# Performance work log

Hardware: AMD Instinct MI355X
Metric: run time of the kernel (lower is better)

## Reference

```python
"""Hybrid macaron decoder layer (Hymba-style parallel head groups).

Per layer:
  x = x + 1/2 * SwiGLU_1(RMSNorm(x))
  h = RMSNorm(x); [A | B] = split(h @ W_in)
      A: dilated sliding-window softmax attention with ALiBi, LongNet mixture of
         (window, dilation) = (128,1), (512,4), (2048,16), merged by softmax denominators
      B: chunked gated DeltaNet with short causal conv on q/k/v, per-head decay,
         output gated RMSNorm
  x = x + W_out @ concat(A_out, B_out)
  x = x + 1/2 * SwiGLU_2(RMSNorm(x))
final RMSNorm.

Inputs: x (BATCH, SEQ, D_MODEL) float32; per-layer weights stacked on a leading DEPTH axis.
Output: (BATCH, SEQ, D_MODEL).
"""
import jax
import jax.numpy as jnp
from jax import lax
import numpy as np

D_MODEL = 1024
BATCH = 4
SEQ = 4096
DEPTH = 1

ATTN_HEADS = 8
ATTN_HEAD_DIM = 64
ATTN_WIDTH = ATTN_HEADS * ATTN_HEAD_DIM
DILATED_PATTERNS = ((128, 1), (512, 4), (2048, 16))
ATTN_BLOCK = 128
DN_HEADS = 4
DN_HEAD_DIM = 128
DN_WIDTH = DN_HEADS * DN_HEAD_DIM
DN_CHUNK = 64
CONV_WIDTH = 4
MIX_WIDTH = ATTN_WIDTH + DN_WIDTH
IN_SECTIONS = (ATTN_WIDTH, ATTN_WIDTH, ATTN_WIDTH, DN_WIDTH, DN_WIDTH, DN_WIDTH, DN_HEADS, DN_HEADS, DN_WIDTH)
IN_COLS = sum(IN_SECTIONS)
D_FF = 2816
NORM_EPS = 1e-6
L2_EPS = 1e-6
INIT_NOISE = 0.02


def rms_norm(x, gain):
    xf = x.astype(jnp.float32)
    y = xf * lax.rsqrt(jnp.mean(xf * xf, axis=-1, keepdims=True) + NORM_EPS)
    return (y * gain.astype(jnp.float32)).astype(x.dtype)


def swiglu(h, w_gate, w_up, w_down):
    return (jax.nn.silu(h @ w_gate) * (h @ w_up)) @ w_down


def alibi_slopes(n_heads):
    return jnp.asarray(np.array([2.0 ** (-8.0 * (i + 1) / n_heads) for i in range(n_heads)], dtype=np.float32))


def dilated_window_attention(q, k, v, slopes, window, dilation):
    """Causal dilated sliding window: query t attends to t - j*dilation, j = 0..window/dilation.

    q, k, v: (B, S, H, Dh) float32. Keys are gathered by stride: the sequence is split into
    `dilation` residue classes, inside each a plain banded window of window/dilation steps.
    Returns normalised output (B,S,H,Dh), row max (B,S,H), softmax denominator (B,S,H).
    """
    B, S, H, Dh = q.shape
    L = S // dilation
    W = window // dilation
    nb = -(-L // ATTN_BLOCK)
    Lp = nb * ATTN_BLOCK

    def residues(t):
        return t.reshape(B, L, dilation, H, Dh).transpose(0, 2, 3, 1, 4).reshape(B * dilation, H, L, Dh)

    qr = jnp.pad(residues(q), ((0, 0), (0, 0), (0, Lp - L), (0, 0))).reshape(B * dilation, H, nb, ATTN_BLOCK, Dh)

    def band(t):
        t = jnp.pad(residues(t), ((0, 0), (0, 0), (ATTN_BLOCK, Lp - L), (0, 0)))
        t = t.reshape(B * dilation, H, nb + 1, ATTN_BLOCK, Dh)
        return jnp.concatenate([t[:, :, :-1], t[:, :, 1:]], axis=3)

    kb, vb = band(k), band(v)
    s = jnp.einsum('zhnqd,zhnkd->zhnqk', qr, kb) * (Dh ** -0.5)
    qi = jnp.arange(ATTN_BLOCK)[:, None]
    kj = jnp.arange(2 * ATTN_BLOCK)[None, :]
    steps = qi + ATTN_BLOCK - kj
    key_idx = jnp.arange(nb)[:, None, None] * ATTN_BLOCK + kj - ATTN_BLOCK
    valid = (steps >= 0) & (steps <= W) & (key_idx >= 0)
    bias = -slopes[:, None, None, None] * (steps * dilation).astype(jnp.float32)
    s = jnp.where(valid, s + bias, -jnp.inf)
    m = jnp.max(s, axis=-1)
    p = jnp.exp(s - m[..., None])
    l = jnp.sum(p, axis=-1)
    o = jnp.einsum('zhnqk,zhnkd->zhnqd', p, vb) / l[..., None]

    def back(t):
        extra = t.shape[4:]
        t = t.reshape(B, dilation, H, Lp, *extra)[:, :, :, :L]
        perm = (0, 3, 1, 2) + tuple(range(4, 4 + len(extra)))
        return t.transpose(perm).reshape(B, S, H, *extra)

    return back(o), back(m), back(l)


def dilated_attention(q, k, v):
    """LongNet mixture of dilations: outputs weighted by their softmax denominators."""
    slopes = alibi_slopes(q.shape[2])
    outs, maxes, denoms = [], [], []
    for window, dilation in DILATED_PATTERNS:
        o, m, l = dilated_window_attention(q, k, v, slopes, window, dilation)
        outs.append(o)
        maxes.append(m)
        denoms.append(l)
    m_all = jnp.stack(maxes)
    wts = jnp.stack(denoms) * jnp.exp(m_all - jnp.max(m_all, axis=0, keepdims=True))
    return jnp.einsum('pbsh,pbshd->bshd', wts, jnp.stack(outs)) / jnp.sum(wts, axis=0)[..., None]


def gated_delta_rule(q, k, v, beta, g):
    """Chunked gated delta rule, S_t = a_t S_{t-1}(I - b_t k_t k_t^T) + b_t v_t k_t^T, o_t = S_t q_t.

    q, k: (B,S,H,Dk) unit-norm; v: (B,S,H,Dv); beta, g: (B,S,H), g = log a_t <= 0. All float32.
    """
    B, S, H, Dk = q.shape
    Dv = v.shape[-1]
    C = DN_CHUNK
    N = S // C

    def chunks(t):
        return jnp.moveaxis(t.reshape(B, N, C, H, *t.shape[3:]), 3, 1)

    q = chunks(q) * (Dk ** -0.5)
    k, v, beta = chunks(k), chunks(v), chunks(beta)
    g = jnp.cumsum(chunks(g), axis=-1)
    causal = jnp.tril(jnp.ones((C, C), dtype=bool))
    strict = jnp.tril(jnp.ones((C, C), dtype=bool), k=-1)
    decay = jnp.exp(jnp.where(causal, g[..., :, None] - g[..., None, :], -jnp.inf))
    k_beta = k * beta[..., None]
    a_mat = jnp.where(strict, jnp.einsum('bhnck,bhnjk->bhncj', k_beta, k) * decay, 0.0)
    eye = jnp.eye(C, dtype=q.dtype)
    rhs = jnp.concatenate([v * beta[..., None], k_beta * jnp.exp(g)[..., None]], axis=-1)
    sol = lax.linalg.triangular_solve(eye + a_mat, rhs, left_side=True, lower=True)
    u, w = sol[..., :Dv], sol[..., Dv:]
    attn_intra = jnp.where(causal, jnp.einsum('bhnck,bhnjk->bhncj', q, k) * decay, 0.0)

    def step(state, xs):
        q_n, k_n, u_n, w_n, g_n, a_n = xs
        v_new = u_n - jnp.einsum('bhck,bhkv->bhcv', w_n, state)
        o_n = (jnp.einsum('bhck,bhkv->bhcv', q_n * jnp.exp(g_n)[..., None], state)
               + jnp.einsum('bhcj,bhjv->bhcv', a_n, v_new))
        g_last = g_n[..., -1]
        k_dec = k_n * jnp.exp(g_last[..., None] - g_n)[..., None]
        state = state * jnp.exp(g_last)[..., None, None] + jnp.einsum('bhck,bhcv->bhkv', k_dec, v_new)
        return state, o_n

    xs = tuple(jnp.moveaxis(t, 2, 0) for t in (q, k, u, w, g, attn_intra))
    state0 = jnp.zeros((B, H, Dk, Dv), q.dtype)
    _, o = lax.scan(step, state0, xs)
    return o.transpose(1, 0, 3, 2, 4).reshape(B, S, H, Dv)


def hybrid_mixer(h, w_in, conv_w, a_log, dt_bias, dn_norm, w_out):
    """h: (B,S,D) normalised input -> (B,S,D) mixed output."""
    B, S, _ = h.shape
    f32 = jnp.float32
    split_points = np.cumsum(IN_SECTIONS)[:-1].tolist()
    aq, ak, av, dq, dk, dv, beta_raw, decay_raw, gate = jnp.split(h @ w_in, split_points, axis=-1)

    def attn_heads(t):
        return t.reshape(B, S, ATTN_HEADS, ATTN_HEAD_DIM).astype(f32)

    attn = dilated_attention(attn_heads(aq), attn_heads(ak), attn_heads(av))
    attn = attn.reshape(B, S, ATTN_WIDTH).astype(h.dtype)

    qkv = jnp.concatenate([dq, dk, dv], axis=-1)
    qkv_pad = jnp.pad(qkv, ((0, 0), (CONV_WIDTH - 1, 0), (0, 0)))
    conv = qkv_pad[:, 0:S] * conv_w[0]
    for j in range(1, CONV_WIDTH):
        conv = conv + qkv_pad[:, j:j + S] * conv_w[j]
    dq, dk, dv = jnp.split(jax.nn.silu(conv).astype(f32), 3, axis=-1)

    def dn_heads(t):
        return t.reshape(B, S, DN_HEADS, DN_HEAD_DIM)

    def l2n(t):
        return t * lax.rsqrt(jnp.sum(t * t, axis=-1, keepdims=True) + L2_EPS)

    beta = jax.nn.sigmoid(beta_raw.astype(f32))
    g = -jnp.exp(a_log.astype(f32)) * jax.nn.softplus(decay_raw.astype(f32) + dt_bias.astype(f32))
    o = gated_delta_rule(l2n(dn_heads(dq)), l2n(dn_heads(dk)), dn_heads(dv), beta, g)
    o = (o * lax.rsqrt(jnp.mean(o * o, axis=-1, keepdims=True) + NORM_EPS) * dn_norm.astype(f32)
         * jax.nn.silu(dn_heads(gate.astype(f32))))
    dn = o.reshape(B, S, DN_WIDTH).astype(h.dtype)

    return jnp.concatenate([attn, dn], axis=-1) @ w_out


def setup_inputs(seed: int = 0) -> dict:
    key = jax.random.key(seed)
    ks = jax.random.split(key, 17)
    f32 = jnp.float32
    L = DEPTH

    def normal(k, shape, scale):
        return jax.random.normal(k, shape, f32) * scale

    def gain(k, shape):
        return 1.0 + INIT_NOISE * jax.random.normal(k, shape, f32)

    dt = jnp.exp(jax.random.uniform(ks[9], (L, DN_HEADS), f32, float(np.log(1e-3)), float(np.log(1e-1))))
    return {
        "x": normal(ks[0], (BATCH, SEQ, D_MODEL), 1.0),
        "norm_ffn1": gain(ks[1], (L, D_MODEL)),
        "ffn1_gate": normal(ks[2], (L, D_MODEL, D_FF), D_MODEL ** -0.5),
        "ffn1_up": normal(ks[3], (L, D_MODEL, D_FF), D_MODEL ** -0.5),
        "ffn1_down": normal(ks[4], (L, D_FF, D_MODEL), D_FF ** -0.5),
        "norm_mix": gain(ks[5], (L, D_MODEL)),
        "w_in": normal(ks[6], (L, D_MODEL, IN_COLS), D_MODEL ** -0.5),
        "conv_w": normal(ks[7], (L, CONV_WIDTH, 3 * DN_WIDTH), CONV_WIDTH ** -0.5),
        "a_log": jnp.log(jax.random.uniform(ks[8], (L, DN_HEADS), f32, 1.0, 16.0)),
        "dt_bias": dt + jnp.log(-jnp.expm1(-dt)),
        "dn_norm": gain(ks[10], (L, DN_HEAD_DIM)),
        "w_out": normal(ks[11], (L, MIX_WIDTH, D_MODEL), MIX_WIDTH ** -0.5),
        "norm_ffn2": gain(ks[12], (L, D_MODEL)),
        "ffn2_gate": normal(ks[13], (L, D_MODEL, D_FF), D_MODEL ** -0.5),
        "ffn2_up": normal(ks[14], (L, D_MODEL, D_FF), D_MODEL ** -0.5),
        "ffn2_down": normal(ks[15], (L, D_FF, D_MODEL), D_FF ** -0.5),
        "norm_final": gain(ks[16], (D_MODEL,)),
    }


def reference(x, norm_ffn1, ffn1_gate, ffn1_up, ffn1_down, norm_mix, w_in, conv_w, a_log, dt_bias,
              dn_norm, w_out, norm_ffn2, ffn2_gate, ffn2_up, ffn2_down, norm_final):
    for i in range(DEPTH):
        x = x + 0.5 * swiglu(rms_norm(x, norm_ffn1[i]), ffn1_gate[i], ffn1_up[i], ffn1_down[i])
        x = x + hybrid_mixer(rms_norm(x, norm_mix[i]), w_in[i], conv_w[i], a_log[i], dt_bias[i],
                             dn_norm[i], w_out[i])
        x = x + 0.5 * swiglu(rms_norm(x, norm_ffn2[i]), ffn2_gate[i], ffn2_up[i], ffn2_down[i])
    return rms_norm(x, norm_final)
```

## Files before the change

kernel.hip:

```cpp
#include <hip/hip_runtime.h>
#include <hip/hip_cooperative_groups.h>
#include <cstdio>
#include <cstdint>
namespace cg = cooperative_groups;
namespace pg8 {
#define PG8_LAS __attribute__((address_space(3)))
typedef unsigned short bf16_t;
typedef short bf16x8 __attribute__((ext_vector_type(8)));
typedef float f32x4 __attribute__((ext_vector_type(4)));
typedef unsigned u32x4 __attribute__((ext_vector_type(4)));
constexpr int BM = 256, BK = 64, HALF = 128, HTB = HALF * BK * 2  , STAGE_BYTES = 8 * HTB, NXCD = 8, WGM = 8;

__host__ __device__ __forceinline__ int lds_byte(int r, int c) { const int st = (r >> 4) * 2 + (c >> 5), rr = r & 15, cc = c & 31, ob = rr * 64 + cc * 2; return st * 1024 + (ob ^ (((ob >> 9) & 1) << 5)); }
__host__ __device__ __forceinline__ void stage_rc(int b, int& R, int& C) { const int st = b / 1024, sb = b % 1024, swz = sb ^ (((sb >> 9) & 1) << 5); R = (st >> 1) * 16 + swz / 64; C = (st & 1) * 32 + (swz % 64) / 2; }
__host__ __device__ __forceinline__ int perm32(int rho) { const int n = rho >> 4, i = rho & 15; return 8 * (i >> 2) + 4 * n + (i & 3); }

struct Unit { int pm, pn; };
struct Gemm { const bf16_t* A; const bf16_t* Bt; int M, N, K; };

struct StaticOrder {
    int nM, nN, nwg, G, c;
    __host__ __device__ void init(int M, int N, int G_, int c_) { nM = M / BM; nN = N / BM; nwg = nM * nN; G = G_; c = c_; }
    __host__ __device__ bool next(int i, Unit& u) const {
        const long L = (long)i * G + c; if (L >= nwg) return false;
// ... 17 lines not shown
#pragma unroll
            for (int m = 0; m < 4; ++m) { bf16_t* rowp = O + (size_t)(row0 + ai * HALF + m * 16) * ldc + col0;
                const f32x4 g0 = acc[ai][0][m][0], g1 = acc[ai][0][m][1], u0 = acc[ai][1][m][0], u1 = acc[ai][1][m][1];
                u32x4 w;
                w.x = cvt_pk_bf16(silu_f(g0[0]) * u0[0], silu_f(g0[1]) * u0[1]); w.y = cvt_pk_bf16(silu_f(g0[2]) * u0[2], silu_f(g0[3]) * u0[3]);
                w.z = cvt_pk_bf16(silu_f(g1[0]) * u1[0], silu_f(g1[1]) * u1[1]); w.w = cvt_pk_bf16(silu_f(g1[2]) * u1[2], silu_f(g1[3]) * u1[3]);
                *(u32x4*)rowp = w; }
    }
};
struct EpiRes {
    static constexpr bool PERM = false, AFTER_DRAIN = false;
    const float* base; float* out; int ldc; float scale;
    __device__ __forceinline__ void operator()(const f32x4 (&acc)[2][2][4][2], const Unit& u, int wr, int wc, int fr, int fq) const {
        const int row0 = u.pm * BM + wr * 64 + fr; const int col0 = u.pn * BM + wc * 32 + 4 * fq;
#pragma unroll
        for (int ai = 0; ai < 2; ++ai)
#pragma unroll
            for (int m = 0; m < 4; ++m) { const size_t off = (size_t)(row0 + ai * HALF + m * 16) * ldc + col0;
#pragma unroll
                for (int bj = 0; bj < 2; ++bj)
#pragma unroll
                    for (int n = 0; n < 2; ++n) { const f32x4 b = *(const f32x4*)(base + off + bj * HALF + n * 16); *(f32x4*)(out + off + bj * HALF + n * 16) = b + acc[ai][bj][m][n] * scale; }
                asm volatile("" ::: "memory"); }
    }
};
struct EpiStoreBf16 {
    static constexpr bool PERM = true, AFTER_DRAIN = false;
    bf16_t* O; int ldc;
    __device__ __forceinline__ void operator()(const f32x4 (&acc)[2][2][4][2], const Unit& u, int wr, int wc, int fr, int fq) const {
        const int row0 = u.pm * BM + wr * 64 + fr; const int col0 = u.pn * BM + wc * 32 + 8 * fq;
#pragma unroll
        for (int ai = 0; ai < 2; ++ai)
#pragma unroll
            for (int m = 0; m < 4; ++m) { bf16_t* rowp = O + (size_t)(row0 + ai * HALF + m * 16) * ldc + col0;
#pragma unroll
                for (int bj = 0; bj < 2; ++bj) { const f32x4 v0 = acc[ai][bj][m][0], v1 = acc[ai][bj][m][1]; u32x4 w;
                    w.x = cvt_pk_bf16(v0[0], v0[1]); w.y = cvt_pk_bf16(v0[2], v0[3]); w.z = cvt_pk_bf16(v1[0], v1[1]); w.w = cvt_pk_bf16(v1[2], v1[3]);
                    *(u32x4*)(rowp + bj * HALF) = w; } }
    }
};
template <class Epi, class Sched, bool ALIGN_EPI = false, bool SP2 = false>
__device__ __forceinline__ void gemm_phase(PG8_LAS unsigned char* lds, const Gemm g, const Sched& S, const Epi& E) {
    const int tid = threadIdx.x, wid = __builtin_amdgcn_readfirstlane(tid >> 6), lane = tid & 63, wr = wid >> 2, wc = wid & 3, fr = lane & 15, fq = lane >> 4;
    const int K = g.K, nt = K / BK;
    unsigned voffA[2], voffB[2];
#pragma unroll
// ... 97 lines not shown
    PG8_WAIT_V(0);
    if constexpr (!ALIGN_EPI) { if (wr == 0) PG8_BAR; }
    PG8_BAR;
    if constexpr (Epi::AFTER_DRAIN) { E.fused(acc, cur, wr, wc, fr, fq, lds, wid, lane); S.done(cur); }
#undef PG8_SA
#undef PG8_SB
#undef PG8_STAGE
#undef PG8_LDA
#undef PG8_LDB
#undef PG8_MMA
#undef PG8_WAIT_V
#undef PG8_WAIT_L
#undef PG8_BAR
#undef PG8_SCHED
}
}
constexpr int M = 16384, D = 1024, FF = 2816, NGU = 5632, NIN = 3584, SEQ = 4096;
constexpr int WIN_COLS = 3592;
constexpr size_t MiB = 1u << 20;
constexpr size_t WS_CTL = 0, CTL_BYTES = 65536;
constexpr size_t WS_WIN = 1 * MiB, WS_WOUT = 8 * MiB, WS_WGU2 = 10 * MiB, WS_WD2 = 21 * MiB;
constexpr size_t WS_XN = 27 * MiB;
constexpr size_t WS_ACT = 59 * MiB;
constexpr size_t WS_BD = 171 * MiB;
constexpr size_t WS_EG = 172 * MiB;
constexpr size_t WS_DN = 184 * MiB;
constexpr size_t WS_WGU1 = 184 * MiB, WS_WD1 = 195 * MiB;
constexpr size_t WS_QG = WS_DN, WS_KD = WS_DN + 16 * MiB, WS_U = WS_DN + 32 * MiB, WS_W = WS_DN + 48 * MiB, WS_A = WS_DN + 64 * MiB;
constexpr size_t WS_END = 256 * MiB;
constexpr int LDS_BYTES = 147456;
constexpr int NWAVES = 8;

#define GAS __attribute__((address_space(1)))
#define LAS __attribute__((address_space(3)))
typedef unsigned short bf16;
typedef unsigned v4u __attribute__((ext_vector_type(4)));
typedef unsigned v2u __attribute__((ext_vector_type(2)));
typedef float f32x4 __attribute__((ext_vector_type(4)));
typedef float f32x2 __attribute__((ext_vector_type(2)));
#define LDS_WAIT() asm volatile("s_waitcnt lgkmcnt(0)" ::: "memory")
__device__ __forceinline__ unsigned f2bf(float f) { unsigned u = __builtin_bit_cast(unsigned, f); return (u + 0x7fffu + ((u >> 16) & 1u)) >> 16; }
__device__ __forceinline__ unsigned pk2(float lo, float hi) { return f2bf(lo) | (f2bf(hi) << 16); }
__device__ __forceinline__ float bflo(unsigned u) { return __uint_as_float(u << 16); }
__device__ __forceinline__ float bfhi(unsigned u) { return __uint_as_float(u & 0xffff0000u); }
__device__ __forceinline__ float bf2f(bf16 v) { return __uint_as_float(((unsigned)v) << 16); }
__device__ __forceinline__ float wave_sum(float v) {
// ... 48 lines not shown
#pragma unroll
    for (int j = 0; j < 4; ++j) { v2u w; w.x = pk2(v[j].x, v[j].y); w.y = pk2(v[j].z, v[j].w); o8[64 * j] = w; }
}

__device__ __forceinline__ int kperm(int x) { return 8 * ((x & 15) >> 2) + 4 * (x >> 4) + (x & 3); }
typedef short bf16x8 __attribute__((ext_vector_type(8)));
typedef __bf16 bf16x2_t __attribute__((ext_vector_type(2)));
__device__ __forceinline__ unsigned cvtpk(float lo, float hi) { f32x2 v = {lo, hi}; bf16x2_t b = __builtin_convertvector(v, bf16x2_t); return __builtin_bit_cast(unsigned, b); }
constexpr int PQ = 0, PK = 17408, PVB = 34816, PKB = 53248, PAS = 71680, PTS = 88320, PMS = 104960, PTB = 121600, PGC = 130816;
__device__ __forceinline__ void dn_prep_item(const Args& a, LAS unsigned char* L8, int ch, int tid, int lane, int wave) {
    unsigned char* ws = a.ws;
    const bf16* PROJ = (const bf16*)(ws + WS_ACT);
    const float* BD = (const float*)(ws + WS_BD);
    const float* conv_w = a.in[7]; const float* a_log = a.in[8]; const float* dt_bias = a.in[9];
    const int bh = ch >> 6, n = ch & 63, b = bh >> 2, h = bh & 3;
    const int tok0 = b * SEQ + n * 64;
    LAS float* As = (LAS float*)(L8 + PAS); LAS float* Ts = (LAS float*)(L8 + PTS); LAS float* Ms = (LAS float*)(L8 + PMS);
    LAS float* gcs = (LAS float*)(L8 + PGC); LAS float* bts = gcs + 64;
    const int jl = lane & 15, kq = lane >> 4;
    unsigned raw[11][3];
#pragma unroll
    for (int i = 0; i < 11; ++i) { const int s = n * 64 + wave * 8 - 3 + i;
#pragma unroll
        for (int sec = 0; sec < 3; ++sec) raw[i][sec] = (s >= 0) ? *(const unsigned*)(PROJ + (size_t)(tok0 + wave * 8 - 3 + i) * NIN + 1536 + sec * 512 + h * 128 + 2 * lane) : 0u; }
    if (wave == 0) {
        const int tok = tok0 + lane;
        const float braw = BD[(size_t)tok * 8 + h], draw = BD[(size_t)tok * 8 + 4 + h] + dt_bias[h];
        const float sp = fmaxf(draw, 0.f) + log1pf(__expf(-fabsf(draw)));
        float g = -expf(a_log[h]) * sp;
#pragma unroll
        for (int o = 1; o < 64; o <<= 1) { const float t = __shfl_up(g, o); if (lane >= o) g += t; }
        gcs[lane] = g; bts[lane] = 1.0f / (1.0f + __expf(-braw));
        if (lane == 63) ((float*)(ws + WS_EG))[ch] = expf(g);
    }
    for (int i = tid; i < 64 * 65; i += 512) Ts[i] = 0.f;
    __syncthreads();
    {
        float cw[3][4][2];
#pragma unroll
        for (int sec = 0; sec < 3; ++sec)
#pragma unroll
            for (int j = 0; j < 4; ++j) { const f32x2 w = *(const f32x2*)(conv_w + j * 1536 + sec * 512 + h * 128 + 2 * lane); cw[sec][j][0] = w.x; cw[sec][j][1] = w.y; }
        const float glast = gcs[63];
        bf16* QG = (bf16*)(ws + WS_QG) + (size_t)ch * 8192; bf16* KD = (bf16*)(ws + WS_KD) + (size_t)ch * 8192;
#pragma unroll
        for (int rr = 0; rr < 8; ++rr) {
            const int r = wave * 8 + rr;
// ... 97 lines not shown
#pragma unroll
        for (int q = 0; q < 4; ++q) { const int nt = ntb + q; f32x4 acc = {0.f, 0.f, 0.f, 0.f};
#pragma unroll
            for (int ks = 0; ks < 2; ++ks) { const bf16x8 vb = *(const LAS bf16x8*)(L8 + PVB + (16 * nt + jl) * 144 + (32 * ks + 8 * kq) * 2);
                acc = __builtin_amdgcn_mfma_f32_16x16x32_bf16(ta[ks], vb, acc, 0, 0, 0); }
            v2u w; w.x = cvtpk(acc[0], acc[1]); w.y = cvtpk(acc[2], acc[3]);
            *(v2u*)(U + (16 * nt + jl) * 64 + 16 * mt + 4 * kq) = w; }
        bf16x8 ka[2];
#pragma unroll
        for (int ks = 0; ks < 2; ++ks) ka[ks] = *(const LAS bf16x8*)(L8 + PKB + (16 * wave + jl) * 144 + (32 * ks + 8 * kq) * 2);
#pragma unroll
        for (int ctile = 0; ctile < 4; ++ctile) { f32x4 acc = {0.f, 0.f, 0.f, 0.f};
#pragma unroll
            for (int ks = 0; ks < 2; ++ks) { const bf16x8 tb = *(const LAS bf16x8*)(L8 + PTB + (16 * ctile + jl) * 144 + (32 * ks + 8 * kq) * 2);
                acc = __builtin_amdgcn_mfma_f32_16x16x32_bf16(ka[ks], tb, acc, 0, 0, 0); }
            v2u w; w.x = cvtpk(-acc[0], -acc[1]); w.y = cvtpk(-acc[2], -acc[3]);
            *(v2u*)(W + (16 * ctile + jl) * 128 + 32 * (wave >> 1) + 8 * kq + 4 * (wave & 1)) = w; }
    }
    __syncthreads();
}

__device__ __forceinline__ bf16x8 pack8(const f32x4& a, const f32x4& b) { v4u w; w.x = cvtpk(a[0], a[1]); w.y = cvtpk(a[2], a[3]); w.z = cvtpk(b[0], b[1]); w.w = cvtpk(b[2], b[3]); return __builtin_bit_cast(bf16x8, w); }
constexpr int SC_W = 0, SC_QG = 17408, SC_KDT = 34816, SC_A = 53248, SC_BUF = 62464;
__device__ __forceinline__ void dn_scan_mfma(const Args& a, LAS unsigned char* L8, int bh, int tid, int lane, int wave) {
    unsigned char* ws = a.ws;
    const int b = bh >> 2, h = bh & 3;
    const int jl = lane & 15, kq = lane >> 4, cs = wave * 16;
    bf16* MIX = (bf16*)(ws + WS_XN);
    const float* EG = (const float*)(ws + WS_EG);
    f32x4 Sacc[8];
#pragma unroll
    for (int T = 0; T < 8; ++T) Sacc[T] = (f32x4){0.f, 0.f, 0.f, 0.f};
    v4u st[7]; v2u ut[4], utn[4];
    const int r16 = tid >> 4, c16 = tid & 15, r8 = tid >> 3, c8 = tid & 7;
#define SC_LOAD(chx) do { const size_t o8 = (size_t)(chx) * 8192; \
        const bf16* Wg = (const bf16*)(ws + WS_W) + o8; const bf16* Qg = (const bf16*)(ws + WS_QG) + o8; const bf16* Kg = (const bf16*)(ws + WS_KD) + o8; const bf16* Ag = (const bf16*)(ws + WS_A) + (size_t)(chx) * 4096; \
        st[0] = *(const v4u*)(Wg + tid * 8); st[1] = *(const v4u*)(Wg + 4096 + tid * 8); st[2] = *(const v4u*)(Qg + tid * 8); st[3] = *(const v4u*)(Qg + 4096 + tid * 8); \
        st[4] = *(const v4u*)(Kg + tid * 8); st[5] = *(const v4u*)(Kg + 4096 + tid * 8); st[6] = *(const v4u*)(Ag + tid * 8); \
        const bf16* Ug = (const bf16*)(ws + WS_U) + o8 + (cs + jl) * 64 + 4 * kq; \
        utn[0] = *(const v2u*)(Ug); utn[1] = *(const v2u*)(Ug + 16); utn[2] = *(const v2u*)(Ug + 32); utn[3] = *(const v2u*)(Ug + 48); } while (0)
#define SC_WRITE(bufp) do { LAS unsigned char* B_ = (bufp); \
        *(LAS v4u*)(B_ + SC_W + r16 * 272 + c16 * 16) = st[0]; *(LAS v4u*)(B_ + SC_W + (r16 + 32) * 272 + c16 * 16) = st[1]; \
        *(LAS v4u*)(B_ + SC_QG + r16 * 272 + c16 * 16) = st[2]; *(LAS v4u*)(B_ + SC_QG + (r16 + 32) * 272 + c16 * 16) = st[3]; \
        *(LAS v4u*)(B_ + SC_KDT + r8 * 144 + c8 * 16) = st[4]; *(LAS v4u*)(B_ + SC_KDT + (r8 + 64) * 144 + c8 * 16) = st[5]; \
        *(LAS v4u*)(B_ + SC_A + r8 * 144 + c8 * 16) = st[6]; } while (0)
    SC_LOAD(bh * 64);
    SC_WRITE(L8);
#pragma unroll
    for (int i = 0; i < 4; ++i) ut[i] = utn[i];
    __syncthreads();
    for (int n = 0; n < 64; ++n) {
        const int ch = bh * 64 + n;
        if (n + 1 < 64) SC_LOAD(ch + 1);
        const float eg = EG[ch];
        const LAS unsigned char* B = L8 + (n & 1) * SC_BUF;
        bf16x8 sb[4];
#pragma unroll
        for (int ks = 0; ks < 4; ++ks) sb[ks] = pack8(Sacc[2 * ks], Sacc[2 * ks + 1]);
        f32x4 vn[4], oa[4];
#pragma unroll
        for (int mt = 0; mt < 4; ++mt) { vn[mt] = (f32x4){bflo(ut[mt].x), bfhi(ut[mt].x), bflo(ut[mt].y), bfhi(ut[mt].y)}; oa[mt] = (f32x4){0.f, 0.f, 0.f, 0.f}; }
#pragma unroll
        for (int mt = 0; mt < 4; ++mt)
#pragma unroll
            for (int ks = 0; ks < 4; ++ks) {
                const bf16x8 wa = *(const LAS bf16x8*)(B + SC_W + (16 * mt + jl) * 272 + (32 * ks + 8 * kq) * 2);
                const bf16x8 qa = *(const LAS bf16x8*)(B + SC_QG + (16 * mt + jl) * 272 + (32 * ks + 8 * kq) * 2);
                vn[mt] = __builtin_amdgcn_mfma_f32_16x16x32_bf16(wa, sb[ks], vn[mt], 0, 0, 0);
                oa[mt] = __builtin_amdgcn_mfma_f32_16x16x32_bf16(qa, sb[ks], oa[mt], 0, 0, 0);
            }
        bf16x8 vb[2];
        vb[0] = pack8(vn[0], vn[1]); vb[1] = pack8(vn[2], vn[3]);
#pragma unroll
        for (int T = 0; T < 8; ++T) { Sacc[T] = Sacc[T] * eg;
#pragma unroll
            for (int k2 = 0; k2 < 2; ++k2) { const bf16x8 ka = *(const LAS bf16x8*)(B + SC_KDT + (16 * T + jl) * 144 + (32 * k2 + 8 * kq) * 2);
                Sacc[T] = __builtin_amdgcn_mfma_f32_16x16x32_bf16(ka, vb[k2], Sacc[T], 0, 0, 0); } }
#pragma unroll
        for (int mt = 0; mt < 4; ++mt)
#pragma unroll
            for (int k2 = 0; k2 < 2; ++k2) { const bf16x8 aa = *(const LAS bf16x8*)(B + SC_A + (16 * mt + jl) * 144 + (32 * k2 + 8 * kq) * 2);
                oa[mt] = __builtin_amdgcn_mfma_f32_16x16x32_bf16(aa, vb[k2], oa[mt], 0, 0, 0); }
        bf16* op = MIX + (size_t)(b * SEQ + n * 64 + 4 * kq) * 1024 + 512 + h * 128 + cs + jl;
#pragma unroll
        for (int mt = 0; mt < 4; ++mt)
#pragma unroll
            for (int e = 0; e < 4; ++e) op[(size_t)(16 * mt + e) * 1024] = (bf16)f2bf(oa[mt][e]);
        if (n + 1 < 64) { SC_WRITE(L8 + ((n + 1) & 1) * SC_BUF);
#pragma unroll
            for (int i = 0; i < 4; ++i) ut[i] = utn[i]; }
        __syncthreads();
    }
#undef SC_LOAD
#undef SC_WRITE
}

typedef float f32x16 __attribute__((ext_vector_type(16)));
typedef short s16x4 __attribute__((ext_vector_type(4)));
__device__ __forceinline__ s16x4 vtr(const LAS unsigned char* p) { return __builtin_bit_cast(s16x4, __builtin_amdgcn_ds_read_tr16_b64_v4i16((LAS s16x4*)p)); }
constexpr int KVP = 144;
constexpr int KV_BYTES = 384 * KVP;
constexpr size_t WS_ML = 173 * MiB;
__device__ __forceinline__ void attn_item(bf16* PROJ, float* ML, LAS unsigned char* L8, int item, int tid, int lane, int wave) {
    asm volatile("" : "+v"(lane));
    const int bh = item / 48, rem = item - bh * 48, p = rem >> 4, sub = rem & 15;
    const int b = bh >> 3, h = bh & 7;
    const int dsh = 2 * p, dil = 1 << dsh, nsh = 4 - dsh;
    const int r = sub >> nsh, qb = sub & ((1 << nsh) - 1);
    const int base = 256 * qb;
    const size_t tokb = (size_t)b * SEQ + r;
#pragma unroll
    for (int i = 0; i < 6; ++i) { const int id = tid + 512 * i, row = id >> 3, ch = id & 7, idx = base - 128 + row;
        v4u kv = (v4u){0u, 0u, 0u, 0u}, vv = (v4u){0u, 0u, 0u, 0u};
        if (idx >= 0) { const bf16* src = PROJ + (tokb + (size_t)dil * idx) * NIN + h * 64 + ch * 8; kv = *(const v4u*)(src + 512); vv = *(const v4u*)(src + 1024); }
        *(LAS v4u*)(L8 + row * KVP + ch * 16) = kv; *(LAS v4u*)(L8 + KV_BYTES + row * KVP + ch * 16) = vv; }
    const int ql = lane & 31, kh = lane >> 5;
    const size_t tokq = tokb + (size_t)dil * (base + 32 * wave + ql);
    bf16x8 qf[4];
#pragma unroll
    for (int s = 0; s < 4; ++s) qf[s] = *(const bf16x8*)(PROJ + tokq * NIN + h * 64 + 16 * s + 8 * kh);
    __syncthreads();
    f32x16 sc[5];
#pragma unroll
    for (int kt = 0; kt < 5; ++kt) { f32x16 acc = {};
#pragma unroll
        for (int s = 0; s < 4; ++s) { const bf16x8 kf = *(const LAS bf16x8*)(L8 + (32 * (wave + kt) + ql) * KVP + (16 * s + 8 * kh) * 2); acc = __builtin_amdgcn_mfma_f32_32x32x16_bf16(kf, qf[s], acc, 0, 0, 0); }
        sc[kt] = acc; }
    const float LOG2E = 1.4426950408889634f;
    const float c1 = 0.125f * LOG2E, c2 = exp2f(-(float)(h + 1)) * (float)dil * LOG2E;
    float mx = -INFINITY;
#pragma unroll
    for (int kt = 0; kt < 5; ++kt)
#pragma unroll
        for (int rr = 0; rr < 16; ++rr) { const int kk = (rr & 3) + 8 * (rr >> 2) + 4 * kh; const int dist = 128 + ql - 32 * kt - kk; const int kidx = base - 128 + 32 * (wave + kt) + kk;
            const bool valid = (dist >= 0) && (dist <= 128) && (kidx >= 0);
            const float v = valid ? sc[kt][rr] * c1 - c2 * (float)dist : -INFINITY; sc[kt][rr] = v; mx = fmaxf(mx, v); }
    mx = fmaxf(mx, __shfl_xor(mx, 32));
    float lsum = 0.f;
#pragma unroll
    for (int kt = 0; kt < 5; ++kt)
#pragma unroll
        for (int rr = 0; rr < 16; ++rr) { const float pv = __builtin_amdgcn_exp2f(sc[kt][rr] - mx); sc[kt][rr] = pv; lsum += pv; }
    lsum += __shfl_xor(lsum, 32);
    f32x16 o[2]; o[0] = (f32x16){}; o[1] = (f32x16){};
    const int q4 = (lane & 15) >> 2, pp = lane & 3, blk = (lane >> 4) & 1;
    const LAS unsigned char* Vb = L8 + KV_BYTES + (4 * kh + q4) * KVP + (16 * blk + 4 * pp) * 2;
#pragma unroll
    for (int kt = 0; kt < 5; ++kt)
#pragma unroll
        for (int s2 = 0; s2 < 2; ++s2) {
            v4u pw; pw.x = cvtpk(sc[kt][8 * s2 + 0], sc[kt][8 * s2 + 1]); pw.y = cvtpk(sc[kt][8 * s2 + 2], sc[kt][8 * s2 + 3]); pw.z = cvtpk(sc[kt][8 * s2 + 4], sc[kt][8 * s2 + 5]); pw.w = cvtpk(sc[kt][8 * s2 + 6], sc[kt][8 * s2 + 7]);
            const bf16x8 pb = __builtin_bit_cast(bf16x8, pw);
            const LAS unsigned char* vr = Vb + (32 * (wave + kt) + 16 * s2) * KVP;
#pragma unroll
            for (int c = 0; c < 2; ++c) { const s16x4 lo = vtr(vr + c * 64), hi = vtr(vr + 8 * KVP + c * 64);
                const bf16x8 va = (bf16x8){lo[0], lo[1], lo[2], lo[3], hi[0], hi[1], hi[2], hi[3]};
                o[c] = __builtin_amdgcn_mfma_f32_32x32x16_bf16(va, pb, o[c], 0, 0, 0); }
        }
    const float inv = 1.0f / lsum;
    bf16* dst = PROJ + tokq * NIN + 1536 + p * 512 + h * 64 + 4 * kh;
#pragma unroll
    for (int c = 0; c < 2; ++c)
#pragma unroll
        for (int g = 0; g < 4; ++g) { v2u w; w.x = cvtpk(o[c][4 * g + 0] * inv, o[c][4 * g + 1] * inv); w.y = cvtpk(o[c][4 * g + 2] * inv, o[c][4 * g + 3] * inv);
            *(v2u*)(dst + 32 * c + 8 * g) = w; }
    if (kh == 0) { float* ml = ML + ((tokq * 8 + h) * 3 + p) * 2; *(f32x2*)ml = (f32x2){mx, lsum}; }
    __syncthreads();
}

#define XB_TMO      128
#define XB_XCNT(j)  (256  + 64 * (j))
#define XB_XSUB(j)  (1280 + 64 * (j))
#define XB_XGEN(j)  (2304 + 64 * (j))
#define XB_TOP      3328
#define XB_TOPGEN   3392
#define XCD_BAR_WORDS 3456
#define XB_SPIN_CAP (1u << 18)

__device__ __forceinline__ unsigned xb_ld(unsigned* p)              { return __hip_atomic_load(p, __ATOMIC_RELAXED, __HIP_MEMORY_SCOPE_AGENT); }
__device__ __forceinline__ unsigned xb_add(unsigned* p, unsigned v) { return __hip_atomic_fetch_add(p, v, __ATOMIC_RELAXED, __HIP_MEMORY_SCOPE_AGENT); }
__device__ __forceinline__ unsigned xb_xcc_id() { return (unsigned)__builtin_amdgcn_s_getreg((3 << 11) | 20) & 0xFu; }
#define XB_SPIN(cond, bar) do { unsigned _sp = 0; while (cond) { __builtin_amdgcn_s_sleep(1); \
    if ((++_sp & 255u) == 0u) { if (xb_ld(&(bar)[XB_TMO])) break; if (_sp > XB_SPIN_CAP) { atomicAdd(&(bar)[XB_TMO], 1u); break; } } } } while (0)
// ... 102 lines not shown
    GSYNC();
    {
        const int lane = opq(tid) & 63;
        const float* w_in = a.in[6]; float* BD = (float*)(ws + WS_BD);
        for (int m = gw; m < M; m += NGW) {
            f32x4 v[4]; rms_row(out + (size_t)m * D, a.in[5], lane, v); store_row_bf16(XN + (size_t)m * D, lane, v);
            float acc[8];
#pragma unroll
            for (int o = 0; o < 8; ++o) acc[o] = 0.f;
#pragma unroll
            for (int j = 0; j < 4; ++j)
#pragma unroll
                for (int i = 0; i < 4; ++i) { const int k = 4 * (lane + 64 * j) + i; const f32x4 w0 = *(const f32x4*)(w_in + (size_t)k * WIN_COLS + 3072), w1 = *(const f32x4*)(w_in + (size_t)k * WIN_COLS + 3076);
                    const float hv = v[j][i];
                    acc[0] += hv * w0.x; acc[1] += hv * w0.y; acc[2] += hv * w0.z; acc[3] += hv * w0.w; acc[4] += hv * w1.x; acc[5] += hv * w1.y; acc[6] += hv * w1.z; acc[7] += hv * w1.w; }
#pragma unroll
            for (int o = 0; o < 8; ++o) acc[o] = wave_sum(acc[o]);
            if (lane == 0) { *(f32x4*)(BD + (size_t)m * 8) = (f32x4){acc[0], acc[1], acc[2], acc[3]}; *(f32x4*)(BD + (size_t)m * 8 + 4) = (f32x4){acc[4], acc[5], acc[6], acc[7]}; }
        }
    }
    GSYNC();
    {
        pg8::Gemm g{XN, Win, M, NIN, D}; pg8::StaticOrder S; S.init(M, NIN, G, (int)blockIdx.x);
        pg8::EpiStoreBf16 E{PROJ, NIN};
        pg8::gemm_phase<pg8::EpiStoreBf16, pg8::StaticOrder, true, true>(L8, g, S, E);
    }
    GSYNC();
    { const int tid_ = opq(tid); for (int ch = blockIdx.x; ch < 1024; ch += G) dn_prep_item(a, L8, ch, tid_, tid_ & 63, wave); }
    GSYNC();
    {
        const int tid_ = opq(tid), lane = tid_ & 63;
        for (int it = blockIdx.x; it < 16; it += G) dn_scan_mfma(a, L8, it, tid_, lane, wave);
        LAS unsigned* bc = (LAS unsigned*)(L8 + 2 * KV_BYTES);
        float* ML = (float*)(ws + WS_ML);
        for (;;) {
            if (tid == 0) bc[0] = atomicAdd(ctl + 64, 1u);
            __syncthreads();
            const unsigned item = bc[0];
            __syncthreads();
            if (item >= 1536u) break;
            attn_item(PROJ, ML, L8, (int)item, tid, lane, wave);
        }
    }
    GSYNC();
    {
        const int lane = opq(tid) & 63;
        const float* dn_norm = a.in[10];
        for (int m = gw; m < M; m += NGW) {
            bf16* op = MIX + (size_t)m * 1024 + 512 + 8 * lane; const bf16* gp = PROJ + (size_t)m * NIN + 3072 + 8 * lane;
            const v4u ow = *(const v4u*)op, gwv = *(const v4u*)gp;
            float o[8] = {bflo(ow.x), bfhi(ow.x), bflo(ow.y), bfhi(ow.y), bflo(ow.z), bfhi(ow.z), bflo(ow.w), bfhi(ow.w)};
            float gt[8] = {bflo(gwv.x), bfhi(gwv.x), bflo(gwv.y), bfhi(gwv.y), bflo(gwv.z), bfhi(gwv.z), bflo(gwv.w), bfhi(gwv.w)};
            float ss = 0.f;
#pragma unroll
            for (int i = 0; i < 8; ++i) ss += o[i] * o[i];
            ss += __shfl_xor(ss, 1); ss += __shfl_xor(ss, 2); ss += __shfl_xor(ss, 4); ss += __shfl_xor(ss, 8);
            const float rs = 1.0f / sqrtf(ss * (1.f / 128.f) + 1e-6f);
            const int d0 = (8 * lane) & 127;
            float r[8];
#pragma unroll
            for (int i = 0; i < 8; ++i) r[i] = o[i] * rs * dn_norm[d0 + i] * (gt[i] / (1.f + __expf(-gt[i])));
            v4u w; w.x = pk2(r[0], r[1]); w.y = pk2(r[2], r[3]); w.z = pk2(r[4], r[5]); w.w = pk2(r[6], r[7]);
            *(v4u*)op = w;
            {
                const int ha = lane >> 3;
                const float* ml = (const float*)(ws + WS_ML) + ((size_t)m * 8 + ha) * 6;
                const f32x2 a0 = *(const f32x2*)ml, a1 = *(const f32x2*)(ml + 2), a2 = *(const f32x2*)(ml + 4);
                const float mm = fmaxf(a0.x, fmaxf(a1.x, a2.x));
                const float w0 = a0.y * __builtin_amdgcn_exp2f(a0.x - mm), w1 = a1.y * __builtin_amdgcn_exp2f(a1.x - mm), w2 = a2.y * __builtin_amdgcn_exp2f(a2.x - mm);
                const float iw = 1.0f / (w0 + w1 + w2);
                const bf16* pp = PROJ + (size_t)m * NIN + 1536 + 8 * lane;
                const v4u p0 = *(const v4u*)pp, p1 = *(const v4u*)(pp + 512), p2 = *(const v4u*)(pp + 1024);
                float rr[8];
                rr[0] = w0 * bflo(p0.x) + w1 * bflo(p1.x) + w2 * bflo(p2.x); rr[1] = w0 * bfhi(p0.x) + w1 * bfhi(p1.x) + w2 * bfhi(p2.x);
                rr[2] = w0 * bflo(p0.y) + w1 * bflo(p1.y) + w2 * bflo(p2.y); rr[3] = w0 * bfhi(p0.y) + w1 * bfhi(p1.y) + w2 * bfhi(p2.y);
                rr[4] = w0 * bflo(p0.z) + w1 * bflo(p1.z) + w2 * bflo(p2.z); rr[5] = w0 * bfhi(p0.z) + w1 * bfhi(p1.z) + w2 * bfhi(p2.z);
                rr[6] = w0 * bflo(p0.w) + w1 * bflo(p1.w) + w2 * bflo(p2.w); rr[7] = w0 * bfhi(p0.w) + w1 * bfhi(p1.w) + w2 * bfhi(p2.w);
                v4u wa; wa.x = pk2(rr[0] * iw, rr[1] * iw); wa.y = pk2(rr[2] * iw, rr[3] * iw); wa.z = pk2(rr[4] * iw, rr[5] * iw); wa.w = pk2(rr[6] * iw, rr[7] * iw);
                *(v4u*)(MIX + (size_t)m * 1024 + 8 * lane) = wa;
            }
        }
    }
    GSYNC();
    {
        pg8::Gemm g{MIX, Wout, M, D, D}; pg8::StaticOrder S; S.init(M, D, G, (int)blockIdx.x);
        pg8::EpiRes E{out, out, D, 1.0f};
        pg8::gemm_phase<pg8::EpiRes, pg8::StaticOrder, true, true>(L8, g, S, E);
    }
    GSYNC();
    { const int ln = opq(tid) & 63; for (int m = gw; m < M; m += NGW) { f32x4 v[4]; rms_row(out + (size_t)m * D, a.in[12], ln, v); store_row_bf16(XN + (size_t)m * D, ln, v); } }
    GSYNC();
    {
        pg8::Gemm g{XN, Wgu2, M, NGU, D}; pg8::StaticOrder S; S.init(M, NGU, G, (int)blockIdx.x);
        pg8::EpiSwiGLU E{ACT, FF};
// ... 39 lines not shown
```

Measured before the change: 1.203 ms.

## Scatter input projection to head-major Q/KV buffers and split DeltaNet scan across blocks

The input-projection GEMM epilogue now writes attention Q and interleaved K/V into head-major contiguous buffers, with the rest going to a narrower 2048-wide buffer. Dilated attention can then load K/V rows contiguously instead of striding across the wide projection row. The DeltaNet scan is split into four column quarters (64 items instead of 16) with a two-deep register prefetch. Attention items are now assigned statically to the blocks not running the scan, replacing the atomic work queue. This trades dynamic load balancing for overlap of scan and attention, and the scattered epilogue stores may cost some write efficiency.

```diff
diff --git a/kernel.hip b/kernel.hip
--- a/kernel.hip
+++ b/kernel.hip
@@ -63,6 +63,26 @@
 #pragma unroll
                     for (int n = 0; n < 2; ++n) { const f32x4 b = *(const f32x4*)(base + off + bj * HALF + n * 16); *(f32x4*)(out + off + bj * HALF + n * 16) = b + acc[ai][bj][m][n] * scale; }
                 asm volatile("" ::: "memory"); }
+    }
+};
+struct EpiProj {
+    static constexpr bool PERM = true, AFTER_DRAIN = false;
+    bf16_t* Qh; bf16_t* KVh; bf16_t* P2;
+    __device__ __forceinline__ void operator()(const f32x4 (&acc)[2][2][4][2], const Unit& u, int wr, int wc, int fr, int fq) const {
+        const int row0 = u.pm * BM + wr * 64 + fr;
+#pragma unroll
+        for (int ai = 0; ai < 2; ++ai)
+#pragma unroll
+            for (int m = 0; m < 4; ++m) { const int row = row0 + ai * HALF + m * 16, bb = row >> 12, t = row & 4095;
+#pragma unroll
+                for (int bj = 0; bj < 2; ++bj) { const int col = u.pn * BM + bj * HALF + wc * 32 + 8 * fq;
+                    bf16_t* dst;
+                    if (u.pn < 6) { const int sec = col >> 9, hc = col & 511, hh = hc >> 6, d = hc & 63; const size_t rt = (size_t)(bb * 8 + hh) * 4096 + t;
+                        dst = (sec == 0) ? Qh + rt * 64 + d : KVh + rt * 128 + (sec - 1) * 64 + d; }
+                    else dst = P2 + (size_t)row * 2048 + (col - 1536);
+                    const f32x4 v0 = acc[ai][bj][m][0], v1 = acc[ai][bj][m][1]; u32x4 w;
+                    w.x = cvt_pk_bf16(v0[0], v0[1]); w.y = cvt_pk_bf16(v0[2], v0[3]); w.z = cvt_pk_bf16(v1[0], v1[1]); w.w = cvt_pk_bf16(v1[2], v1[3]);
+                    *(u32x4*)dst = w; } }
     }
 };
 struct EpiStoreBf16 {
@@ -206,6 +226,8 @@
 constexpr size_t WS_WIN = 1 * MiB, WS_WOUT = 8 * MiB, WS_WGU2 = 10 * MiB, WS_WD2 = 21 * MiB;
 constexpr size_t WS_XN = 27 * MiB;
 constexpr size_t WS_ACT = 59 * MiB;
+constexpr size_t WS_QH = 123 * MiB, WS_KVH = 139 * MiB;
+constexpr int P2LD = 2048;
 constexpr size_t WS_BD = 171 * MiB;
 constexpr size_t WS_EG = 172 * MiB;
 constexpr size_t WS_DN = 184 * MiB;
@@ -300,7 +322,7 @@
 #pragma unroll
     for (int i = 0; i < 11; ++i) { const int s = n * 64 + wave * 8 - 3 + i;
 #pragma unroll
-        for (int sec = 0; sec < 3; ++sec) raw[i][sec] = (s >= 0) ? *(const unsigned*)(PROJ + (size_t)(tok0 + wave * 8 - 3 + i) * NIN + 1536 + sec * 512 + h * 128 + 2 * lane) : 0u; }
+        for (int sec = 0; sec < 3; ++sec) raw[i][sec] = (s >= 0) ? *(const unsigned*)(PROJ + (size_t)(tok0 + wave * 8 - 3 + i) * P2LD + sec * 512 + h * 128 + 2 * lane) : 0u; }
     if (wave == 0) {
         const int tok = tok0 + lane;
         const float braw = BD[(size_t)tok * 8 + h], draw = BD[(size_t)tok * 8 + 4 + h] + dt_bias[h];
@@ -444,38 +466,28 @@
 
 __device__ __forceinline__ bf16x8 pack8(const f32x4& a, const f32x4& b) { v4u w; w.x = cvtpk(a[0], a[1]); w.y = cvtpk(a[2], a[3]); w.z = cvtpk(b[0], b[1]); w.w = cvtpk(b[2], b[3]); return __builtin_bit_cast(bf16x8, w); }
 constexpr int SC_W = 0, SC_QG = 17408, SC_KDT = 34816, SC_A = 53248, SC_BUF = 62464;
-__device__ __forceinline__ void dn_scan_mfma(const Args& a, LAS unsigned char* L8, int bh, int tid, int lane, int wave) {
-    unsigned char* ws = a.ws;
-    const int b = bh >> 2, h = bh & 3;
-    const int jl = lane & 15, kq = lane >> 4, cs = wave * 16;
-    bf16* MIX = (bf16*)(ws + WS_XN);
-    const float* EG = (const float*)(ws + WS_EG);
-    f32x4 Sacc[8];
-#pragma unroll
-    for (int T = 0; T < 8; ++T) Sacc[T] = (f32x4){0.f, 0.f, 0.f, 0.f};
-    v4u st[7]; v2u ut[4], utn[4];
+struct ScanRegs { v4u st[7]; v2u ut[4]; };
+__device__ __forceinline__ void sc_load(ScanRegs& R, const unsigned char* ws, int chx, int tid, int ucol, int kq) {
+    const size_t o8 = (size_t)chx * 8192;
+    const bf16* Wg = (const bf16*)(ws + WS_W) + o8; const bf16* Qg = (const bf16*)(ws + WS_QG) + o8; const bf16* Kg = (const bf16*)(ws + WS_KD) + o8; const bf16* Ag = (const bf16*)(ws + WS_A) + (size_t)chx * 4096;
+    R.st[0] = *(const v4u*)(Wg + tid * 8); R.st[1] = *(const v4u*)(Wg + 4096 + tid * 8); R.st[2] = *(const v4u*)(Qg + tid * 8); R.st[3] = *(const v4u*)(Qg + 4096 + tid * 8);
+    R.st[4] = *(const v4u*)(Kg + tid * 8); R.st[5] = *(const v4u*)(Kg + 4096 + tid * 8); R.st[6] = *(const v4u*)(Ag + tid * 8);
+    const bf16* Ug = (const bf16*)(ws + WS_U) + o8 + ucol * 64 + 4 * kq;
+    R.ut[0] = *(const v2u*)(Ug); R.ut[1] = *(const v2u*)(Ug + 16); R.ut[2] = *(const v2u*)(Ug + 32); R.ut[3] = *(const v2u*)(Ug + 48);
+}
+__device__ __forceinline__ void sc_write(const ScanRegs& R, LAS unsigned char* B_, int tid) {
     const int r16 = tid >> 4, c16 = tid & 15, r8 = tid >> 3, c8 = tid & 7;
-#define SC_LOAD(chx) do { const size_t o8 = (size_t)(chx) * 8192; \
-        const bf16* Wg = (const bf16*)(ws + WS_W) + o8; const bf16* Qg = (const bf16*)(ws + WS_QG) + o8; const bf16* Kg = (const bf16*)(ws + WS_KD) + o8; const bf16* Ag = (const bf16*)(ws + WS_A) + (size_t)(chx) * 4096; \
-        st[0] = *(const v4u*)(Wg + tid * 8); st[1] = *(const v4u*)(Wg + 4096 + tid * 8); st[2] = *(const v4u*)(Qg + tid * 8); st[3] = *(const v4u*)(Qg + 4096 + tid * 8); \
-        st[4] = *(const v4u*)(Kg + tid * 8); st[5] = *(const v4u*)(Kg + 4096 + tid * 8); st[6] = *(const v4u*)(Ag + tid * 8); \
-        const bf16* Ug = (const bf16*)(ws + WS_U) + o8 + (cs + jl) * 64 + 4 * kq; \
-        utn[0] = *(const v2u*)(Ug); utn[1] = *(const v2u*)(Ug + 16); utn[2] = *(const v2u*)(Ug + 32); utn[3] = *(const v2u*)(Ug + 48); } while (0)
-#define SC_WRITE(bufp) do { LAS unsigned char* B_ = (bufp); \
-        *(LAS v4u*)(B_ + SC_W + r16 * 272 + c16 * 16) = st[0]; *(LAS v4u*)(B_ + SC_W + (r16 + 32) * 272 + c16 * 16) = st[1]; \
-        *(LAS v4u*)(B_ + SC_QG + r16 * 272 + c16 * 16) = st[2]; *(LAS v4u*)(B_ + SC_QG + (r16 + 32) * 272 + c16 * 16) = st[3]; \
-        *(LAS v4u*)(B_ + SC_KDT + r8 * 144 + c8 * 16) = st[4]; *(LAS v4u*)(B_ + SC_KDT + (r8 + 64) * 144 + c8 * 16) = st[5]; \
-        *(LAS v4u*)(B_ + SC_A + r8 * 144 + c8 * 16) = st[6]; } while (0)
-    SC_LOAD(bh * 64);
-    SC_WRITE(L8);
-#pragma unroll
-    for (int i = 0; i < 4; ++i) ut[i] = utn[i];
-    __syncthreads();
-    for (int n = 0; n < 64; ++n) {
-        const int ch = bh * 64 + n;
-        if (n + 1 < 64) SC_LOAD(ch + 1);
-        const float eg = EG[ch];
-        const LAS unsigned char* B = L8 + (n & 1) * SC_BUF;
+    *(LAS v4u*)(B_ + SC_W + r16 * 272 + c16 * 16) = R.st[0]; *(LAS v4u*)(B_ + SC_W + (r16 + 32) * 272 + c16 * 16) = R.st[1];
+    *(LAS v4u*)(B_ + SC_QG + r16 * 272 + c16 * 16) = R.st[2]; *(LAS v4u*)(B_ + SC_QG + (r16 + 32) * 272 + c16 * 16) = R.st[3];
+    *(LAS v4u*)(B_ + SC_KDT + r8 * 144 + c8 * 16) = R.st[4]; *(LAS v4u*)(B_ + SC_KDT + (r8 + 64) * 144 + c8 * 16) = R.st[5];
+    *(LAS v4u*)(B_ + SC_A + r8 * 144 + c8 * 16) = R.st[6];
+}
+__device__ __forceinline__ void sc_step(const unsigned char* ws, LAS unsigned char* L8, bf16* MIX, int bh, int b, int h, int n, bool cw_, int tid, int jl, int kq, int cs, float egv,
+                                        f32x4 (&Sacc)[8], v2u (&ut)[4], ScanRegs& RL, ScanRegs& RW) {
+    if (n + 2 < 64) sc_load(RL, ws, bh * 64 + n + 2, tid, cs + jl, kq);
+    const float eg = __builtin_bit_cast(float, __builtin_amdgcn_readlane(__builtin_bit_cast(int, egv), n));
+    const LAS unsigned char* B = L8 + (n & 1) * SC_BUF;
+    if (cw_) {
         bf16x8 sb[4];
 #pragma unroll
         for (int ks = 0; ks < 4; ++ks) sb[ks] = pack8(Sacc[2 * ks], Sacc[2 * ks + 1]);
@@ -508,13 +520,34 @@
         for (int mt = 0; mt < 4; ++mt)
 #pragma unroll
             for (int e = 0; e < 4; ++e) op[(size_t)(16 * mt + e) * 1024] = (bf16)f2bf(oa[mt][e]);
-        if (n + 1 < 64) { SC_WRITE(L8 + ((n + 1) & 1) * SC_BUF);
-#pragma unroll
-            for (int i = 0; i < 4; ++i) ut[i] = utn[i]; }
-        __syncthreads();
-    }
-#undef SC_LOAD
-#undef SC_WRITE
+    }
+    if (n + 1 < 64) { sc_write(RW, L8 + ((n + 1) & 1) * SC_BUF, tid);
+#pragma unroll
+        for (int i = 0; i < 4; ++i) ut[i] = RW.ut[i]; }
+    __syncthreads();
+}
+__device__ __forceinline__ void dn_scan_mfma(const Args& a, LAS unsigned char* L8, int item, int tid, int lane, int wave) {
+    unsigned char* ws = a.ws;
+    const int bh = item >> 2, qtr = item & 3, b = bh >> 2, h = bh & 3;
+    const bool cw_ = wave < 2;
+    const int jl = lane & 15, kq = lane >> 4, cs = qtr * 32 + (wave & 1) * 16;
+    bf16* MIX = (bf16*)(ws + WS_XN);
+    const float* EG = (const float*)(ws + WS_EG);
+    f32x4 Sacc[8];
+#pragma unroll
+    for (int T = 0; T < 8; ++T) Sacc[T] = (f32x4){0.f, 0.f, 0.f, 0.f};
+    const float egv = EG[bh * 64 + lane];
+    ScanRegs R0, R1; v2u ut[4];
+    sc_load(R0, ws, bh * 64, tid, cs + jl, kq);
+    sc_load(R1, ws, bh * 64 + 1, tid, cs + jl, kq);
+    sc_write(R0, L8, tid);
+#pragma unroll
+    for (int i = 0; i < 4; ++i) ut[i] = R0.ut[i];
+    __syncthreads();
+    for (int n = 0; n < 64; n += 2) {
+        sc_step(ws, L8, MIX, bh, b, h, n, cw_, tid, jl, kq, cs, egv, Sacc, ut, R0, R1);
+        sc_step(ws, L8, MIX, bh, b, h, n + 1, cw_, tid, jl, kq, cs, egv, Sacc, ut, R1, R0);
+    }
 }
 
 typedef float f32x16 __attribute__((ext_vector_type(16)));
@@ -523,24 +556,25 @@
 constexpr int KVP = 144;
 constexpr int KV_BYTES = 384 * KVP;
 constexpr size_t WS_ML = 173 * MiB;
-__device__ __forceinline__ void attn_item(bf16* PROJ, float* ML, LAS unsigned char* L8, int item, int tid, int lane, int wave) {
+__device__ __forceinline__ void attn_item(const bf16* Qh, const bf16* KVh, bf16* PROJ, float* ML, LAS unsigned char* L8, int item, int tid, int lane, int wave) {
     asm volatile("" : "+v"(lane));
     const int bh = item / 48, rem = item - bh * 48, p = rem >> 4, sub = rem & 15;
     const int b = bh >> 3, h = bh & 7;
     const int dsh = 2 * p, dil = 1 << dsh, nsh = 4 - dsh;
     const int r = sub >> nsh, qb = sub & ((1 << nsh) - 1);
     const int base = 256 * qb;
-    const size_t tokb = (size_t)b * SEQ + r;
-#pragma unroll
-    for (int i = 0; i < 6; ++i) { const int id = tid + 512 * i, row = id >> 3, ch = id & 7, idx = base - 128 + row;
-        v4u kv = (v4u){0u, 0u, 0u, 0u}, vv = (v4u){0u, 0u, 0u, 0u};
-        if (idx >= 0) { const bf16* src = PROJ + (tokb + (size_t)dil * idx) * NIN + h * 64 + ch * 8; kv = *(const v4u*)(src + 512); vv = *(const v4u*)(src + 1024); }
-        *(LAS v4u*)(L8 + row * KVP + ch * 16) = kv; *(LAS v4u*)(L8 + KV_BYTES + row * KVP + ch * 16) = vv; }
+    const bf16* KVb = KVh + (size_t)(bh * 4096 + r) * 128;
+#pragma unroll
+    for (int i = 0; i < 12; ++i) { const int id = tid + 512 * i, row = id >> 4, ch = id & 15, idx = base - 128 + row;
+        v4u kv = (v4u){0u, 0u, 0u, 0u};
+        if (idx >= 0) kv = *(const v4u*)(KVb + (size_t)(dil * idx) * 128 + ch * 8);
+        *(LAS v4u*)(L8 + ((ch & 8) ? KV_BYTES : 0) + row * KVP + (ch & 7) * 16) = kv; }
     const int ql = lane & 31, kh = lane >> 5;
-    const size_t tokq = tokb + (size_t)dil * (base + 32 * wave + ql);
+    const int tq = r + dil * (base + 32 * wave + ql);
+    const size_t tokq = (size_t)b * SEQ + tq;
     bf16x8 qf[4];
 #pragma unroll
-    for (int s = 0; s < 4; ++s) qf[s] = *(const bf16x8*)(PROJ + tokq * NIN + h * 64 + 16 * s + 8 * kh);
+    for (int s = 0; s < 4; ++s) qf[s] = *(const bf16x8*)(Qh + ((size_t)bh * 4096 + tq) * 64 + 16 * s + 8 * kh);
     __syncthreads();
     f32x16 sc[5];
 #pragma unroll
@@ -580,7 +614,7 @@
                 o[c] = __builtin_amdgcn_mfma_f32_32x32x16_bf16(va, pb, o[c], 0, 0, 0); }
         }
     const float inv = 1.0f / lsum;
-    bf16* dst = PROJ + tokq * NIN + 1536 + p * 512 + h * 64 + 4 * kh;
+    bf16* dst = PROJ + tokq * P2LD + p * 512 + h * 64 + 4 * kh;
 #pragma unroll
     for (int c = 0; c < 2; ++c)
 #pragma unroll
@@ -729,24 +763,19 @@
     GSYNC();
     {
         pg8::Gemm g{XN, Win, M, NIN, D}; pg8::StaticOrder S; S.init(M, NIN, G, (int)blockIdx.x);
-        pg8::EpiStoreBf16 E{PROJ, NIN};
-        pg8::gemm_phase<pg8::EpiStoreBf16, pg8::StaticOrder, true, true>(L8, g, S, E);
+        pg8::EpiProj E{(bf16*)(ws + WS_QH), (bf16*)(ws + WS_KVH), PROJ};
+        pg8::gemm_phase<pg8::EpiProj, pg8::StaticOrder, true, true>(L8, g, S, E);
     }
     GSYNC();
     { const int tid_ = opq(tid); for (int ch = blockIdx.x; ch < 1024; ch += G) dn_prep_item(a, L8, ch, tid_, tid_ & 63, wave); }
     GSYNC();
     {
         const int tid_ = opq(tid), lane = tid_ & 63;
-        for (int it = blockIdx.x; it < 16; it += G) dn_scan_mfma(a, L8, it, tid_, lane, wave);
-        LAS unsigned* bc = (LAS unsigned*)(L8 + 2 * KV_BYTES);
+        for (int it = blockIdx.x; it < 64; it += G) dn_scan_mfma(a, L8, it, tid_, lane, wave);
         float* ML = (float*)(ws + WS_ML);
-        for (;;) {
-            if (tid == 0) bc[0] = atomicAdd(ctl + 64, 1u);
-            __syncthreads();
-            const unsigned item = bc[0];
-            __syncthreads();
-            if (item >= 1536u) break;
-            attn_item(PROJ, ML, L8, (int)item, tid, lane, wave);
+        if ((int)blockIdx.x >= 64 || G <= 64) {
+            const int nb = (G > 64) ? G - 64 : G, j0 = (G > 64) ? (int)blockIdx.x - 64 : (int)blockIdx.x;
+            for (int item = j0; item < 1536; item += nb) attn_item((const bf16*)(ws + WS_QH), (const bf16*)(ws + WS_KVH), PROJ, ML, L8, item, tid, lane, wave);
         }
     }
     GSYNC();
@@ -754,7 +783,7 @@
         const int lane = opq(tid) & 63;
         const float* dn_norm = a.in[10];
         for (int m = gw; m < M; m += NGW) {
-            bf16* op = MIX + (size_t)m * 1024 + 512 + 8 * lane; const bf16* gp = PROJ + (size_t)m * NIN + 3072 + 8 * lane;
+            bf16* op = MIX + (size_t)m * 1024 + 512 + 8 * lane; const bf16* gp = PROJ + (size_t)m * P2LD + 1536 + 8 * lane;
             const v4u ow = *(const v4u*)op, gwv = *(const v4u*)gp;
             float o[8] = {bflo(ow.x), bfhi(ow.x), bflo(ow.y), bfhi(ow.y), bflo(ow.z), bfhi(ow.z), bflo(ow.w), bfhi(ow.w)};
             float gt[8] = {bflo(gwv.x), bfhi(gwv.x), bflo(gwv.y), bfhi(gwv.y), bflo(gwv.z), bfhi(gwv.z), bflo(gwv.w), bfhi(gwv.w)};
@@ -776,7 +805,7 @@
                 const float mm = fmaxf(a0.x, fmaxf(a1.x, a2.x));
                 const float w0 = a0.y * __builtin_amdgcn_exp2f(a0.x - mm), w1 = a1.y * __builtin_amdgcn_exp2f(a1.x - mm), w2 = a2.y * __builtin_amdgcn_exp2f(a2.x - mm);
                 const float iw = 1.0f / (w0 + w1 + w2);
-                const bf16* pp = PROJ + (size_t)m * NIN + 1536 + 8 * lane;
+                const bf16* pp = PROJ + (size_t)m * P2LD + 8 * lane;
                 const v4u p0 = *(const v4u*)pp, p1 = *(const v4u*)(pp + 512), p2 = *(const v4u*)(pp + 1024);
                 float rr[8];
                 rr[0] = w0 * bflo(p0.x) + w1 * bflo(p1.x) + w2 * bflo(p2.x); rr[1] = w0 * bfhi(p0.x) + w1 * bfhi(p1.x) + w2 * bfhi(p2.x);
```

After: 1.177 ms. 1.02x faster.
